# Kernel tuning notes

Measured on AMD Instinct MI355X. Metric: run time of the kernel, lower is better.

Reference implementation:

```python
"""Two layers of a chunk-causal hybrid streaming-encoder trunk.

Each layer is one sandwich-normalised mixer sub-layer:
    h = RMSNorm_pre(x)
    z = h @ W_in   (one combined projection; columns partitioned among all mixers)
    A: banded chunk attention (own chunk + 8 previous chunks of 64 frames) with a
       learned per-head relative-position bias indexed by clipped distance,
       times a SiLU gate path
    B: short gated conv  B * dwconv3_causal(C * h_b), times a SiLU gate path
    C: chunked gMLP spatial gating  u * (W_s LN(v) + b) over 128-frame chunks,
       W_s lower-triangular per channel group, times a SiLU gate path
    each branch -> D_MODEL via its own projection, merged by per-channel sigmoid
    gates computed from h, then one output projection W_out
    x <- x + RMSNorm_post(merged @ W_out)
Input  x: (BATCH, SEQ, D_MODEL) float32; per-layer parameters stacked over DEPTH.
Output: (BATCH, SEQ, D_MODEL).
"""
import jax, jax.numpy as jnp
from jax import lax
import numpy as np

D_MODEL = 2048
BATCH = 8
SEQ = 2048
DEPTH = 2

CHUNK = 64
N_PREV_CHUNKS = 8
BAND = (N_PREV_CHUNKS + 1) * CHUNK

D_ATT = D_MODEL // 2
N_HEADS_A = 16
HEAD_DIM_A = D_ATT // N_HEADS_A
MAX_REL = 256
N_REL = CHUNK + MAX_REL

D_CONV = D_MODEL // 2
CONV_WIDTH = 3

D_SGU = D_MODEL // 2
SGU_CHUNK = 128
N_GROUPS_C = 8
GROUP_CH = D_SGU // N_GROUPS_C

N_BRANCH = 3
EPS = 1e-6
NEG_INF = -1e30

SPLIT_SIZES = (D_ATT, D_ATT, D_ATT, D_ATT,
               D_CONV, D_CONV, D_CONV, D_CONV,
               D_SGU, D_SGU, D_SGU,
               N_BRANCH * D_MODEL)
IN_COLS = sum(SPLIT_SIZES)


def _rms_norm(x, g):
    xf = x.astype(jnp.float32)
    r = lax.rsqrt(jnp.mean(xf * xf, axis=-1, keepdims=True) + EPS)
    return (xf * r * g.astype(jnp.float32)).astype(x.dtype)


def _layer_norm(x, g, b):
    xf = x.astype(jnp.float32)
    mu = jnp.mean(xf, axis=-1, keepdims=True)
    var = jnp.mean(jnp.square(xf - mu), axis=-1, keepdims=True)
    y = (xf - mu) * lax.rsqrt(var + EPS) * g.astype(jnp.float32) + b.astype(jnp.float32)
    return y.astype(x.dtype)


def _band_bias(rel_bias):
    q_idx = jnp.arange(CHUNK)[:, None]
    k_idx = jnp.arange(BAND)[None, :]
    dist = q_idx + N_PREV_CHUNKS * CHUNK - k_idx
    idx = jnp.clip(dist, -(CHUNK - 1), MAX_REL) + (CHUNK - 1)
    return rel_bias[:, idx].astype(jnp.float32)


def _chunk_band_attention(q, k, v, rel_bias):
    b, s, h, dh = q.shape
    n_chunks = s // CHUNK
    pad = N_PREV_CHUNKS * CHUNK
    kp = jnp.pad(k, ((0, 0), (pad, 0), (0, 0), (0, 0)))
    vp = jnp.pad(v, ((0, 0), (pad, 0), (0, 0), (0, 0)))
    qc = q.reshape(b, n_chunks, CHUNK, h, dh).transpose(1, 0, 2, 3, 4)
    bias = _band_bias(rel_bias)
    scale = HEAD_DIM_A ** -0.5
    k_off = jnp.arange(BAND)

    def one_chunk(args):
        c, qb = args
        start = c * CHUNK
        kb = lax.dynamic_slice_in_dim(kp, start, BAND, axis=1)
        vb = lax.dynamic_slice_in_dim(vp, start, BAND, axis=1)
        sc = jnp.einsum('bqhd,bkhd->bhqk', qb, kb).astype(jnp.float32) * scale + bias
        valid = (start - pad + k_off) >= 0
        sc = jnp.where(valid[None, None, None, :], sc, NEG_INF)
        p = jax.nn.softmax(sc, axis=-1).astype(vb.dtype)
        return jnp.einsum('bhqk,bkhd->bqhd', p, vb)

    out = lax.map(one_chunk, (jnp.arange(n_chunks), qc))
    return out.transpose(1, 0, 2, 3, 4).reshape(b, s, h * dh)


def _causal_dwconv(x, w):
    return lax.conv_general_dilated(
        x, w[:, None, :].astype(x.dtype), window_strides=(1,),
        padding=[(CONV_WIDTH - 1, 0)], dimension_numbers=('NWC', 'WIO', 'NWC'),
        feature_group_count=x.shape[-1])


def _spatial_gating(u, v, ln_g, ln_b, sp_w, sp_b):
    b, s, _ = v.shape
    vn = _layer_norm(v, ln_g, ln_b)
    vg = vn.reshape(b, s // SGU_CHUNK, SGU_CHUNK, N_GROUPS_C, GROUP_CH)
    mask = jnp.tril(jnp.ones((SGU_CHUNK, SGU_CHUNK), dtype=sp_w.dtype))
    mixed = jnp.einsum('gts,bnsgc->bntgc', sp_w * mask, vg)
    mixed = mixed + sp_b.T[None, None, :, :, None]
    return u * mixed.reshape(b, s, D_SGU)


def _layer(x, pre_g, w_in, rel_bias, conv_w, ln_g, ln_b, sp_w, sp_b,
           w_a, w_b, w_c, w_out, post_g):
    b, s, _ = x.shape
    h = _rms_norm(x, pre_g)
    z = h @ w_in
    points = [int(p) for p in np.cumsum(SPLIT_SIZES)[:-1]]
    (q, k, v, g_a, gate_bb, gate_cc, h_b, g_b,
     u, v_c, g_c, m) = jnp.split(z, points, axis=-1)

    heads = lambda t: t.reshape(b, s, N_HEADS_A, HEAD_DIM_A)
    o_a = _chunk_band_attention(heads(q), heads(k), heads(v), rel_bias)
    y_a = (o_a * jax.nn.silu(g_a)) @ w_a

    o_b = gate_bb * _causal_dwconv(gate_cc * h_b, conv_w)
    y_b = (o_b * jax.nn.silu(g_b)) @ w_b

    o_c = _spatial_gating(jax.nn.gelu(u), jax.nn.gelu(v_c), ln_g, ln_b, sp_w, sp_b)
    y_c = (o_c * jax.nn.silu(g_c)) @ w_c

    gts = jax.nn.sigmoid(m.astype(jnp.float32)).astype(x.dtype)
    gt_a, gt_b, gt_c = jnp.split(gts, N_BRANCH, axis=-1)
    merged = gt_a * y_a + gt_b * y_b + gt_c * y_c
    y = merged @ w_out
    return x + _rms_norm(y, post_g)


def setup_inputs(seed: int = 0) -> dict:
    key = jax.random.key(seed)
    ks = jax.random.split(key, 16)
    L = DEPTH
    nrm = lambda k, shape, sc: jax.random.normal(k, shape, jnp.float32) * sc
    return {
        "x": nrm(ks[0], (BATCH, SEQ, D_MODEL), 1.0),
        "pre_norm": 1.0 + nrm(ks[1], (L, D_MODEL), 0.02),
        "w_in": nrm(ks[2], (L, D_MODEL, IN_COLS), D_MODEL ** -0.5),
        "rel_bias": nrm(ks[3], (L, N_HEADS_A, N_REL), 0.2),
        "conv_w": nrm(ks[4], (L, CONV_WIDTH, D_CONV), 0.5),
        "sgu_ln_g": 1.0 + nrm(ks[5], (L, D_SGU), 0.02),
        "sgu_ln_b": nrm(ks[6], (L, D_SGU), 0.02),
        "spatial_w": nrm(ks[7], (L, N_GROUPS_C, SGU_CHUNK, SGU_CHUNK), SGU_CHUNK ** -0.5),
        "spatial_b": 1.0 + nrm(ks[8], (L, N_GROUPS_C, SGU_CHUNK), 0.1),
        "w_branch_a": nrm(ks[9], (L, D_ATT, D_MODEL), D_ATT ** -0.5),
        "w_branch_b": nrm(ks[10], (L, D_CONV, D_MODEL), D_CONV ** -0.5),
        "w_branch_c": nrm(ks[11], (L, D_SGU, D_MODEL), D_SGU ** -0.5),
        "w_out": nrm(ks[12], (L, D_MODEL, D_MODEL), D_MODEL ** -0.5),
        "post_norm": 1.0 + nrm(ks[13], (L, D_MODEL), 0.02),
    }


def reference(x, pre_norm, w_in, rel_bias, conv_w, sgu_ln_g, sgu_ln_b,
              spatial_w, spatial_b, w_branch_a, w_branch_b, w_branch_c,
              w_out, post_norm):
    for i in range(DEPTH):
        x = _layer(x, pre_norm[i], w_in[i], rel_bias[i], conv_w[i],
                   sgu_ln_g[i], sgu_ln_b[i], spatial_w[i], spatial_b[i],
                   w_branch_a[i], w_branch_b[i], w_branch_c[i],
                   w_out[i], post_norm[i])
    return x
```

## Files before the change

### kernel.hip

```cpp
#include <hip/hip_runtime.h>
#include <hip/hip_cooperative_groups.h>
#include <cstdio>
#include <cstdint>
namespace cg = cooperative_groups;

#define LAS __attribute__((address_space(3)))
typedef unsigned short bf16_t;
typedef short bf16x8 __attribute__((ext_vector_type(8)));
typedef float f32x4 __attribute__((ext_vector_type(4)));
typedef float f32x2 __attribute__((ext_vector_type(2)));
typedef float f32x16 __attribute__((ext_vector_type(16)));
typedef unsigned u32x4 __attribute__((ext_vector_type(4)));
typedef unsigned u32x2 __attribute__((ext_vector_type(2)));
typedef __bf16 bf16x2_t __attribute__((ext_vector_type(2)));
typedef int i32x4 __attribute__((ext_vector_type(4)));

#ifndef MK_N_LAUNCHES
#define MK_N_LAUNCHES 1
#endif

constexpr int MT = 16384;
constexpr int SEQ = 2048;
constexpr int DM = 2048;
constexpr int NIN = 17408;
constexpr int DH = 1024;
constexpr int NREL = 320;
constexpr int PT = MT + 64;
constexpr float LOG2E = 1.4426950408889634f;
constexpr float QSCALE = 0.125f * LOG2E;
constexpr float EPSN = 1e-6f;
constexpr int NBF = 8 * 1024; constexpr int NI8 = NIN - NBF;

constexpr size_t MiB = 1u << 20;
constexpr size_t WS_WIN = 2 * MiB;
constexpr size_t WS_WBR = 138 * MiB;
constexpr size_t WS_WOUT = 162 * MiB;
constexpr size_t WS_H = 178 * MiB;
constexpr size_t WS_SEG = 242 * MiB;
constexpr size_t WS_GATES = 594 * MiB;
constexpr size_t WS_O = 786 * MiB;
constexpr size_t WS_SGUW = 882 * MiB;
constexpr size_t WS_VT = 884 * MiB;
constexpr size_t WS_VCT = 918 * MiB;
constexpr size_t WS_H8 = 952 * MiB;
constexpr size_t WS_W8 = 984 * MiB;
constexpr size_t WS_HS = 1020 * MiB;
constexpr size_t WS_END = 1021 * MiB;
constexpr size_t WS_COLMAX = 16384;
constexpr size_t SEGB = 32 * MiB;
constexpr size_t WS_MERGED16 = WS_SEG + 4 * SEGB;
constexpr size_t WS_Y = WS_SEG + 6 * SEGB;

constexpr int LDS_BYTES = 163840;

__device__ __forceinline__ unsigned pk2(float lo, float hi) { f32x2 v = {lo, hi}; bf16x2_t b = __builtin_convertvector(v, bf16x2_t); return __builtin_bit_cast(unsigned, b); }
__device__ __forceinline__ unsigned q8x4(float a, float b, float c, float d) {
    const int ia = (int)__builtin_rintf(a), ib = (int)__builtin_rintf(b), ic = (int)__builtin_rintf(c), id = (int)__builtin_rintf(d);
    return (unsigned)(ia & 0xff) | ((unsigned)(ib & 0xff) << 8) | ((unsigned)(ic & 0xff) << 16) | ((unsigned)id << 24); }
__device__ __forceinline__ float bflo(unsigned u) { return __uint_as_float(u << 16); }
__device__ __forceinline__ float bfhi(unsigned u) { return __uint_as_float(u & 0xffff0000u); }
__device__ __forceinline__ float fast_sigmoid(float w) { return __builtin_amdgcn_rcpf(1.0f + __builtin_amdgcn_exp2f(-w * LOG2E)); }
__device__ __forceinline__ float wave_sum(float v) {
#pragma unroll
    for (int o = 1; o < 64; o <<= 1) v += __shfl_xor(v, o);
    return v;
}
#define MFMA32(a, b, c) __builtin_amdgcn_mfma_f32_32x32x16_bf16((a), (b), (c), 0, 0, 0)

namespace pg8 {
constexpr int BM = 256, BK = 64, HALF = 128, HTB = HALF * BK * 2, STAGE_BYTES = 8 * HTB, NXCD = 8, WGM = 8;
__device__ __forceinline__ int lds_byte(int r, int c) { const int st = (r >> 4) * 2 + (c >> 5), rr = r & 15, cc = c & 31, ob = rr * 64 + cc * 2; return st * 1024 + (ob ^ (((ob >> 9) & 1) << 5)); }
__device__ __forceinline__ void stage_rc(int b, int& R, int& C) { const int st = b / 1024, sb = b % 1024, swz = sb ^ (((sb >> 9) & 1) << 5); R = (st >> 1) * 16 + swz / 64; C = (st & 1) * 32 + (swz % 64) / 2; }
__device__ __forceinline__ int perm32(int rho) { const int n = rho >> 4, i = rho & 15; return 8 * (i >> 2) + 4 * n + (i & 3); }

struct Unit { int pm, pn, z; };
struct Gemm { const bf16_t* A; const bf16_t* Bt; int M, N, K; size_t zA, zB; };

template <int NZ> struct TileOrder {
    int nM, nN, nwg, G, c, wgm;
    __device__ void init(int M, int N, int G_, int c_, int wgm_ = WGM) { nM = M / BM; nN = N / BM; nwg = nM * nN; G = G_; c = c_; wgm = wgm_; }
    __device__ bool next(int i, Unit& u) const {
        const int ti = i / NZ; u.z = i - ti * NZ;
        const long L = (long)ti * G + c; if (L >= nwg) return false;
        int wgid = (int)L; { const int q = nwg / NXCD, r = nwg % NXCD, xcd = wgid % NXCD, off = wgid / NXCD; wgid = (xcd < r ? xcd * (q + 1) : r * (q + 1) + (xcd - r) * q) + off; }
        const int nig = wgm * nN, gid = wgid / nig, fm = gid * wgm, gsz = (nM - fm) < wgm ? (nM - fm) : wgm;
        u.pm = fm + ((wgid % nig) % gsz); u.pn = (wgid % nig) / gsz; return true;
    }
};


template <int MODE> __device__ __forceinline__ f32x2 act2(f32x2 v, float sc) {
    if constexpr (MODE == 0) return v * sc;
    f32x2 t;
    if constexpr (MODE == 2) { const f32x2 x2 = v * v; t = v * (x2 * (-0.10294325f) + (-2.3022082f)); }
    else t = v * (-LOG2E);
    if constexpr (MODE == 3) { t.x = fminf(t.x, 20.f); t.y = fminf(t.y, 20.f); }
    f32x2 d; d.x = __builtin_amdgcn_exp2f(t.x); d.y = __builtin_amdgcn_exp2f(t.y);
    d = d + 1.0f;
    f32x2 r; r.x = __builtin_amdgcn_rcpf(d.x); r.y = __builtin_amdgcn_rcpf(d.y);
    if constexpr (MODE == 3) return r;
    return v * r;
}
template <int MODE, bool TR, bool I8 = false>
__device__ __forceinline__ void epi_in_tile(const f32x4 (&acc)[2][2][4][2], bf16_t* __restrict__ base, int ldc, int row0, int col0, float sc,
                                            const float* __restrict__ hs = nullptr, const float* __restrict__ cmx = nullptr) {
    f32x4 cs[2][2];
    if constexpr (I8) {
#pragma unroll
        for (int bj = 0; bj < 2; ++bj) { cs[bj][0] = *(const f32x4*)(cmx + bj * HALF) * (1.f / 127.f); cs[bj][1] = *(const f32x4*)(cmx + bj * HALF + 4) * (1.f / 127.f); }
    }
#pragma unroll
    for (int ai = 0; ai < 2; ++ai)
#pragma unroll
        for (int m = 0; m < 4; ++m) {
            const int row = row0 + ai * HALF + m * 16;
            float rs = 1.f; if constexpr (I8) rs = hs[row];
#pragma unroll
            for (int bj = 0; bj < 2; ++bj) {
                f32x4 a0 = acc[ai][bj][m][0], a1 = acc[ai][bj][m][1];
                if constexpr (I8) { const i32x4 i0 = __builtin_bit_cast(i32x4, a0), i1 = __builtin_bit_cast(i32x4, a1);
                    a0 = (f32x4){(float)i0[0], (float)i0[1], (float)i0[2], (float)i0[3]} * rs * cs[bj][0];
                    a1 = (f32x4){(float)i1[0], (float)i1[1], (float)i1[2], (float)i1[3]} * rs * cs[bj][1]; }
                const f32x2 p0 = act2<MODE>((f32x2){a0[0], a0[1]}, sc), p1 = act2<MODE>((f32x2){a0[2], a0[3]}, sc);
                const f32x2 p2 = act2<MODE>((f32x2){a1[0], a1[1]}, sc), p3 = act2<MODE>((f32x2){a1[2], a1[3]}, sc);
                u32x4 w; w.x = pk2(p0.x, p0.y); w.y = pk2(p1.x, p1.y); w.z = pk2(p2.x, p2.y); w.w = pk2(p3.x, p3.y);
                if constexpr (!TR) {
                    *(u32x4*)(base + (size_t)row * ldc + col0 + bj * HALF) = w;
                } else {
                    bf16_t* tp = base + (size_t)(col0 + bj * HALF) * PT + row;
                    tp[0 * (size_t)PT] = (bf16_t)(w.x & 0xffffu); tp[1 * (size_t)PT] = (bf16_t)(w.x >> 16);
                    tp[2 * (size_t)PT] = (bf16_t)(w.y & 0xffffu); tp[3 * (size_t)PT] = (bf16_t)(w.y >> 16);
                    tp[4 * (size_t)PT] = (bf16_t)(w.z & 0xffffu); tp[5 * (size_t)PT] = (bf16_t)(w.z >> 16);
                    tp[6 * (size_t)PT] = (bf16_t)(w.w & 0xffffu); tp[7 * (size_t)PT] = (bf16_t)(w.w >> 16);
                }
            }
        }
}
struct EpiIn {
    static constexpr bool PERM = true;
    unsigned char* seg;
    bf16_t* gates;
    bf16_t* vt; bf16_t* vct;
    __device__ __forceinline__ bool reset(const Unit&) const { return true; }
    __device__ __forceinline__ void operator()(const f32x4 (&acc)[2][2][4][2], const Unit& u, int wr, int wc, int fr, int fq) const {
        const int colt = u.pn * BM;
        const int row0 = u.pm * BM + wr * 64 + fr;
        const int lc = wc * 32 + 8 * fq;
        const int s = colt >> 10; const int col0 = (colt & 1023) + lc;
        bf16_t* base = (bf16_t*)(seg + (size_t)s * SEGB);
        if (s == 3 || s == 7) epi_in_tile<1, false>(acc, base, DH, row0, col0, 1.f);
        else if (s == 2) epi_in_tile<0, true>(acc, vt, 0, row0, col0, 1.f);
        else epi_in_tile<0, false>(acc, base, DH, row0, col0, s == 0 ? QSCALE : 1.f);
    }
};

struct EpiIn8 {
    static constexpr bool PERM = true;
    unsigned char* seg; bf16_t* gates; bf16_t* vct; const float* hs; const float* colmax;
    __device__ __forceinline__ bool reset(const Unit&) const { return true; }
    __device__ __forceinline__ void operator()(const f32x4 (&acc)[2][2][4][2], const Unit& u, int wr, int wc, int fr, int fq) const {
        const int colt = NBF + u.pn * BM;
        const int row0 = u.pm * BM + wr * 64 + fr;
        const int lc = wc * 32 + 8 * fq;
        const float* cmx = colmax + u.pn * BM + lc;
        if (colt >= 11 * DH) { epi_in_tile<3, false, true>(acc, gates, 3 * DM, row0, colt - 11 * DH + lc, 1.f, hs, cmx); return; }
        const int s = colt >> 10; const int col0 = (colt & 1023) + lc;
        bf16_t* base = (bf16_t*)(seg + (size_t)s * SEGB);
        if (s == 10) epi_in_tile<1, false, true>(acc, base, DH, row0, col0, 1.f, hs, cmx);
        else if (s == 9) epi_in_tile<2, true, true>(acc, vct, 0, row0, col0, 1.f, hs, cmx);
        else epi_in_tile<2, false, true>(acc, base, DH, row0, col0, 1.f, hs, cmx);
    }
};

struct EpiPlain {
    static constexpr bool PERM = true;
    bf16_t* O; int ldc;
    __device__ __forceinline__ bool reset(const Unit&) const { return true; }
    __device__ __forceinline__ void operator()(const f32x4 (&acc)[2][2][4][2], const Unit& u, int wr, int wc, int fr, int fq) const {
        const int row0 = u.pm * BM + wr * 64 + fr, col0 = u.pn * BM + wc * 32 + 8 * fq;
#pragma unroll
        for (int ai = 0; ai < 2; ++ai)
#pragma unroll
            for (int m = 0; m < 4; ++m) { bf16_t* rowp = O + (size_t)(row0 + ai * HALF + m * 16) * ldc + col0;
#pragma unroll
                for (int bj = 0; bj < 2; ++bj) { const f32x4 v0 = acc[ai][bj][m][0], v1 = acc[ai][bj][m][1];
                    u32x4 w; w.x = pk2(v0[0], v0[1]); w.y = pk2(v0[2], v0[3]); w.z = pk2(v1[0], v1[1]); w.w = pk2(v1[2], v1[3]);
                    *(u32x4*)(rowp + bj * HALF) = w; } }
    }
};

struct EpiMerge {
    static constexpr bool PERM = true;
    const bf16_t* __restrict__ gates; bf16_t* __restrict__ out;
    __device__ __forceinline__ bool reset(const Unit& u) const { return u.z == 2; }
    __device__ __forceinline__ void operator()(f32x4 (&acc)[2][2][4][2], const Unit& u, int wr, int wc, int fr, int fq) const {
        const int row0 = u.pm * BM + wr * 64 + fr, col0 = u.pn * BM + wc * 32 + 8 * fq;
        const int z = u.z;
        const bf16_t* gz = gates + (size_t)row0 * (3 * DM) + z * DM + col0;
        if (z < 2) {
#pragma unroll
            for (int ai = 0; ai < 2; ++ai) {
                u32x4 gn[4][2], gd[4][2];
#pragma unroll
                for (int m = 0; m < 4; ++m)
#pragma unroll
                    for (int bj = 0; bj < 2; ++bj) { const bf16_t* p = gz + (size_t)(ai * HALF + m * 16) * (3 * DM) + bj * HALF; gn[m][bj] = *(const u32x4*)p; gd[m][bj] = *(const u32x4*)(p + DM); }
#pragma unroll
                for (int m = 0; m < 4; ++m)
#pragma unroll
                    for (int bj = 0; bj < 2; ++bj) {
                        const u32x4 a = gn[m][bj], d = gd[m][bj];
                        f32x4& v0 = acc[ai][bj][m][0]; f32x4& v1 = acc[ai][bj][m][1];
                        v0[0] *= bflo(a.x) * __builtin_amdgcn_rcpf(bflo(d.x)); v0[1] *= bfhi(a.x) * __builtin_amdgcn_rcpf(bfhi(d.x));
                        v0[2] *= bflo(a.y) * __builtin_amdgcn_rcpf(bflo(d.y)); v0[3] *= bfhi(a.y) * __builtin_amdgcn_rcpf(bfhi(d.y));
                        v1[0] *= bflo(a.z) * __builtin_amdgcn_rcpf(bflo(d.z)); v1[1] *= bfhi(a.z) * __builtin_amdgcn_rcpf(bfhi(d.z));
                        v1[2] *= bflo(a.w) * __builtin_amdgcn_rcpf(bflo(d.w)); v1[3] *= bfhi(a.w) * __builtin_amdgcn_rcpf(bfhi(d.w));
                    }
            }
        } else {
#pragma unroll
            for (int ai = 0; ai < 2; ++ai) {
                u32x4 gn[4][2];
#pragma unroll
                for (int m = 0; m < 4; ++m)
#pragma unroll
                    for (int bj = 0; bj < 2; ++bj) gn[m][bj] = *(const u32x4*)(gz + (size_t)(ai * HALF + m * 16) * (3 * DM) + bj * HALF);
#pragma unroll
                for (int m = 0; m < 4; ++m)
#pragma unroll
                    for (int bj = 0; bj < 2; ++bj) {
                        const u32x4 a = gn[m][bj];
                        const f32x4 v0 = acc[ai][bj][m][0], v1 = acc[ai][bj][m][1];
                        u32x4 w; w.x = pk2(v0[0] * bflo(a.x), v0[1] * bfhi(a.x)); w.y = pk2(v0[2] * bflo(a.y), v0[3] * bfhi(a.y));
                        w.z = pk2(v1[0] * bflo(a.z), v1[1] * bfhi(a.z)); w.w = pk2(v1[2] * bflo(a.w), v1[3] * bfhi(a.w));
                        *(u32x4*)(out + (size_t)(row0 + ai * HALF + m * 16) * DM + col0 + bj * HALF) = w;
                    }
            }
        }
    }
};

template <class Epi, class Sched, bool ALIGN_EPI, bool I8 = false>
__device__ __forceinline__ void gemm_phase(LAS unsigned char* lds, const Gemm g, const Sched& S, const Epi& E) {
    const int tid = threadIdx.x, wid = __builtin_amdgcn_readfirstlane(tid >> 6), lane = tid & 63, wr = wid >> 2, wc = wid & 3, fr = lane & 15, fq = lane >> 4;
    const int K = g.K, nt = K / BK;
    unsigned voffA[2], voffB[2];
#pragma unroll
    for (int i = 0; i < 2; ++i) { int R, C; stage_rc(tid * 16 + i * 8192, R, C); const int Rb = Epi::PERM ? ((R & ~31) + perm32(R & 31)) : R;
        voffA[i] = (unsigned)(R * K + C) * 2u; voffB[i] = (unsigned)(Rb * K + C) * 2u; }
    const size_t kstep = (size_t)(BK * 2);
    const size_t hstep = (size_t)HALF * K * 2;
    const size_t tstep = 2 * hstep;
    const unsigned ldsw = (unsigned)wid * 1024u;
    const int aoff = lds_byte(wr * 64 + fr, fq * 8), boff = lds_byte(wc * 32 + fr, fq * 8);
#define PG8_SA(b, h) (((b) * 2 + (h)) * HTB)
#define PG8_SB(b, h) ((4 + (b) * 2 + (h)) * HTB)
#define PG8_STAGE(bufoff, gbase, voff) do { _Pragma("unroll") for (int _i = 0; _i < 2; ++_i) \
        __builtin_amdgcn_global_load_lds((const unsigned*)((const char*)(gbase) + (voff)[_i]), (LAS unsigned*)(lds + (bufoff) + ldsw + _i * 8192), 16, 0, 0); } while (0)
#define PG8_LDA(dst, b, h) do { _Pragma("unroll") for (int m = 0; m < 4; ++m) _Pragma("unroll") for (int k = 0; k < 2; ++k) dst[m][k] = *(const LAS bf16x8*)(lds + PG8_SA(b, h) + aoff + m * 2048 + k * 1024); } while (0)
#define PG8_LDB(dst, b, h) do { _Pragma("unroll") for (int n = 0; n < 2; ++n) _Pragma("unroll") for (int k = 0; k < 2; ++k) dst[n][k] = *(const LAS bf16x8*)(lds + PG8_SB(b, h) + boff + n * 2048 + k * 1024); } while (0)
#define PG8_MMA(ai, bj, At, Bt) do { __builtin_amdgcn_s_setprio(1); _Pragma("unroll") for (int m = 0; m < 4; ++m) _Pragma("unroll") for (int n = 0; n < 2; ++n) _Pragma("unroll") for (int k = 0; k < 2; ++k) { \
        if constexpr (I8) acc[ai][bj][m][n] = __builtin_bit_cast(f32x4, __builtin_amdgcn_mfma_i32_16x16x64_i8(__builtin_bit_cast(i32x4, Bt[n][k]), __builtin_bit_cast(i32x4, At[m][k]), __builtin_bit_cast(i32x4, acc[ai][bj][m][n]), 0, 0, 0)); \
        else acc[ai][bj][m][n] = __builtin_amdgcn_mfma_f32_16x16x32_bf16(Bt[n][k], At[m][k], acc[ai][bj][m][n], 0, 0, 0); } __builtin_amdgcn_s_setprio(0); } while (0)
#define PG8_WAIT_V(n) asm volatile("s_waitcnt vmcnt(" #n ")" ::: "memory")
#define PG8_WAIT_L(n) asm volatile("s_waitcnt lgkmcnt(" #n ")" ::: "memory")
#define PG8_BAR __builtin_amdgcn_s_barrier()
#define PG8_SCHED __builtin_amdgcn_sched_barrier(0)
    Unit cur, nxt; int ui = 0;
    if (!S.next(0, cur)) return;
    f32x4 acc[2][2][4][2];
#pragma unroll
    for (int a = 0; a < 2; ++a)
#pragma unroll
        for (int b = 0; b < 2; ++b)
#pragma unroll
            for (int m = 0; m < 4; ++m)
#pragma unroll
                for (int n = 0; n < 2; ++n) acc[a][b][m][n] = (f32x4){0.f, 0.f, 0.f, 0.f};
    bf16x8 At[4][2], B0[2][2], B1[2][2];
    const char* cA = (const char*)g.A + (size_t)cur.z * g.zA + (size_t)cur.pm * tstep; const char* cB = (const char*)g.Bt + (size_t)cur.z * g.zB + (size_t)cur.pn * tstep;
    PG8_STAGE(PG8_SB(0, 0), cB, voffB); PG8_STAGE(PG8_SB(0, 1), cB + hstep, voffB); PG8_STAGE(PG8_SA(0, 0), cA, voffA); PG8_STAGE(PG8_SA(0, 1), cA + hstep, voffA);
    if (wr == 1) PG8_BAR;
    PG8_WAIT_V(2); PG8_BAR;
    PG8_STAGE(PG8_SB(1, 0), cB + kstep, voffB); PG8_STAGE(PG8_SA(1, 0), cA + kstep, voffA); PG8_STAGE(PG8_SB(1, 1), cB + hstep + kstep, voffB);
    PG8_WAIT_V(6); PG8_BAR;
    for (;;) {
        const bool has_next = S.next(ui + 1, nxt);
        const char* nA = has_next ? (const char*)g.A + (size_t)nxt.z * g.zA + (size_t)nxt.pm * tstep : cA;
        const char* nB = has_next ? (const char*)g.Bt + (size_t)nxt.z * g.zB + (size_t)nxt.pn * tstep : cB;
        for (int t = 0; t < nt; t += 2) {
            const bool last = (t == nt - 2);
            const char* a1 = cA + (size_t)(t + 1) * kstep;
            const char* a2 = last ? nA : cA + (size_t)(t + 2) * kstep; const char* b2 = last ? nB : cB + (size_t)(t + 2) * kstep;
            const char* a3 = a2 + kstep; const char* b3 = b2 + kstep;
            PG8_LDB(B0, 0, 0); PG8_LDB(B1, 0, 1); PG8_SCHED; PG8_LDA(At, 0, 0); PG8_STAGE(PG8_SA(1, 1), a1 + hstep, voffA);
            PG8_WAIT_V(8); PG8_WAIT_L(0); PG8_BAR; PG8_MMA(0, 0, At, B0); PG8_MMA(0, 1, At, B1); PG8_BAR; PG8_SCHED;
            PG8_LDA(At, 0, 1); PG8_STAGE(PG8_SB(0, 0), b2, voffB); PG8_STAGE(PG8_SB(0, 1), b2 + hstep, voffB); PG8_STAGE(PG8_SA(0, 0), a2, voffA);
            PG8_WAIT_V(8); PG8_WAIT_L(0); PG8_BAR; PG8_MMA(1, 0, At, B0); PG8_MMA(1, 1, At, B1); PG8_BAR; PG8_SCHED;
            PG8_LDB(B0, 1, 0); PG8_LDB(B1, 1, 1); PG8_SCHED; PG8_LDA(At, 1, 0); PG8_STAGE(PG8_SA(0, 1), a2 + hstep, voffA);
            PG8_WAIT_V(8); PG8_WAIT_L(0); PG8_BAR; PG8_MMA(0, 0, At, B0); PG8_MMA(0, 1, At, B1); PG8_BAR; PG8_SCHED;
            PG8_LDA(At, 1, 1); PG8_STAGE(PG8_SB(1, 0), b3, voffB); PG8_STAGE(PG8_SB(1, 1), b3 + hstep, voffB); PG8_STAGE(PG8_SA(1, 0), a3, voffA);
            PG8_WAIT_V(8); PG8_WAIT_L(0); PG8_BAR; PG8_MMA(1, 0, At, B0); PG8_MMA(1, 1, At, B1); PG8_BAR; PG8_SCHED;
        }
        if constexpr (ALIGN_EPI) { if (wr == 0) PG8_BAR; }
        E(acc, cur, wr, wc, fr, fq);
        if (!has_next) break;
        if (E.reset(cur)) {
#pragma unroll
        for (int a = 0; a < 2; ++a)
#pragma unroll
            for (int b = 0; b < 2; ++b)
#pragma unroll
                for (int m = 0; m < 4; ++m)
#pragma unroll
                    for (int n = 0; n < 2; ++n) acc[a][b][m][n] = (f32x4){0.f, 0.f, 0.f, 0.f};
        }
        cur = nxt; cA = nA; cB = nB; ++ui;
        if constexpr (ALIGN_EPI) { if (wr == 1) PG8_BAR; }
    }
    PG8_WAIT_V(0);
    if constexpr (!ALIGN_EPI) { if (wr == 0) PG8_BAR; }
    PG8_BAR;
#undef PG8_SA
#undef PG8_SB
#undef PG8_STAGE
#undef PG8_LDA
#undef PG8_LDB
#undef PG8_MMA
#undef PG8_WAIT_V
#undef PG8_WAIT_L
#undef PG8_BAR
#undef PG8_SCHED
}
}

#define GAS __attribute__((address_space(1)))
#define RLX_AGENT __ATOMIC_RELAXED, __HIP_MEMORY_SCOPE_AGENT
#define XB_TMO      128
#define XB_XCNT(j)  (256  + 64 * (j))
#define XB_XSUB(j)  (1280 + 64 * (j))
#define XB_XGEN(j)  (2304 + 64 * (j))
#define XB_TOP      3328
#define XB_TOPGEN   3392
#define XCD_BAR_WORDS 3456
#define XB_SPIN_CAP (1u << 18)

__device__ __forceinline__ unsigned xb_ld(unsigned* p)              { return __hip_atomic_load(p, __ATOMIC_RELAXED, __HIP_MEMORY_SCOPE_AGENT); }
__device__ __forceinline__ unsigned xb_add(unsigned* p, unsigned v) { return __hip_atomic_fetch_add(p, v, __ATOMIC_RELAXED, __HIP_MEMORY_SCOPE_AGENT); }
__device__ __forceinline__ unsigned xb_xcc_id() { return (unsigned)__builtin_amdgcn_s_getreg((3 << 11) | 20) & 0xFu; }
#define XB_SPIN(cond, bar) do { unsigned _sp = 0; while (cond) { __builtin_amdgcn_s_sleep(1); \
    if ((++_sp & 255u) == 0u) { if (xb_ld(&(bar)[XB_TMO])) break; if (_sp > XB_SPIN_CAP) { atomicAdd(&(bar)[XB_TMO], 1u); break; } } } } while (0)

struct XcdBarrier {
    unsigned* bar; unsigned x;
    volatile LAS unsigned* st;
};

__device__ __forceinline__ XcdBarrier xcd_barrier_post(unsigned* bar, volatile LAS unsigned* st) {
    XcdBarrier b; b.bar = bar; b.x = xb_xcc_id(); b.st = st;
    if (threadIdx.x == 0) (void)xb_add(&bar[XB_XCNT(b.x)], 1u);
    return b;
}
__device__ __forceinline__ void xcd_barrier_complete(unsigned* bar, unsigned x, unsigned& nloc, unsigned& nx) {
    const unsigned G = gridDim.x * gridDim.y * gridDim.z;
    unsigned sum, cnt, mine, sp = 0u;
    for (;;) {
        sum = 0u; cnt = 0u; mine = 0u;
#pragma unroll
        for (unsigned j = 0; j < 16; ++j) { const unsigned c = xb_ld(&bar[XB_XCNT(j)]); sum += c; cnt += (c > 0u) ? 1u : 0u; mine = (j == x) ? c : mine; }
        if (sum == G) break;
        __builtin_amdgcn_s_sleep(1);
        if ((++sp & 255u) == 0u) { if (xb_ld(&bar[XB_TMO])) break; if (sp > XB_SPIN_CAP) { atomicAdd(&bar[XB_TMO], 1u); break; } }
    }
    nloc = mine > 0u ? mine : 1u; nx = cnt > 0u ? cnt : 1u;
}

__device__ __forceinline__ void xcd_barrier(const XcdBarrier& b) {
    asm volatile("s_waitcnt vmcnt(0)" ::: "memory");
    __syncthreads();
    if (threadIdx.x == 0) {
        unsigned* bar = b.bar;
        __builtin_amdgcn_s_waitcnt(0);
        unsigned nloc = b.st[0], nx = b.st[1];
        if (nloc == 0u) { xcd_barrier_complete(bar, b.x, nloc, nx); b.st[0] = nloc; b.st[1] = nx; }
        const unsigned old = xb_add(&bar[XB_XSUB(b.x)], 1u);
        const unsigned gen = old / nloc;
        if (old + 1u == (gen + 1u) * nloc) {
            __builtin_amdgcn_fence(__ATOMIC_RELEASE, "agent");
            asm volatile("s_waitcnt vmcnt(0)" ::: "memory");
            const unsigned og = xb_add(&bar[XB_TOP], 1u);
            const unsigned tg = og / nx;
            if (og + 1u == (tg + 1u) * nx) xb_add(&bar[XB_TOPGEN], 1u);
            else XB_SPIN(xb_ld(&bar[XB_TOPGEN]) == tg, bar);
            __builtin_amdgcn_fence(__ATOMIC_ACQUIRE, "agent");
            xb_add(&bar[XB_XGEN(b.x)], 1u);
            asm volatile("s_waitcnt vmcnt(0)" ::: "memory");
        } else {
            XB_SPIN(xb_ld(&bar[XB_XGEN(b.x)]) == gen, bar);
            __builtin_amdgcn_fence(__ATOMIC_ACQUIRE, "agent");
            asm volatile("s_waitcnt vmcnt(0)" ::: "memory");
        }
    }
    __syncthreads();
}

__device__ __forceinline__ void transpose_item(const float* __restrict__ W, int K, int N, bf16_t* __restrict__ WT, LAS float* scr, int kb, int nb, int lane) {
    const int k0 = 64 * kb, n0 = 32 * nb;
    float tv[32];
#pragma unroll
    for (int i = 0; i < 32; ++i) { const int kk = 2 * i + (lane >> 5); tv[i] = W[(size_t)(k0 + kk) * N + n0 + (lane & 31)]; }
#pragma unroll
    for (int i = 0; i < 32; ++i) { const int kk = 2 * i + (lane >> 5); scr[kk * 33 + (lane & 31)] = tv[i]; }
    asm volatile("s_waitcnt lgkmcnt(0)" ::: "memory");
    const int c = lane & 7;
#pragma unroll
    for (int j = 0; j < 4; ++j) { const int n = (lane >> 3) + 8 * j; const LAS float* s = scr + (8 * c) * 33 + n;
        u32x4 o; o.x = pk2(s[0 * 33], s[1 * 33]); o.y = pk2(s[2 * 33], s[3 * 33]); o.z = pk2(s[4 * 33], s[5 * 33]); o.w = pk2(s[6 * 33], s[7 * 33]);
        *(u32x4*)(WT + (size_t)(n0 + n) * K + k0 + 8 * c) = o; }
    asm volatile("s_waitcnt lgkmcnt(0)" ::: "memory");
}

__device__ __forceinline__ void quant_cols_unit(const float* __restrict__ W, unsigned char* __restrict__ W8, float* __restrict__ colmax, int cb, LAS unsigned char* lds, int tid) {
    const int lane = tid & 63, w = __builtin_amdgcn_readfirstlane(tid >> 6);
    const int n0 = NBF + 32 * cb;
    LAS float* scr = (LAS float*)(lds + w * 16384);
    LAS float* pm = (LAS float*)(lds + 131072);
    float tv[4][32];
#pragma unroll
    for (int q = 0; q < 4; ++q) { const int k0 = 64 * (w + 8 * q);
#pragma unroll
        for (int i = 0; i < 32; ++i) { const int kk = 2 * i + (lane >> 5); tv[q][i] = W[(size_t)(k0 + kk) * NIN + n0 + (lane & 31)]; } }
    float mx = 0.f;
#pragma unroll
    for (int q = 0; q < 4; ++q)
#pragma unroll
        for (int i = 0; i < 32; ++i) mx = fmaxf(mx, fabsf(tv[q][i]));
    mx = fmaxf(mx, __shfl_xor(mx, 32));
    if (lane < 32) pm[w * 32 + lane] = mx;
    __syncthreads();
    float cm = 0.f;
#pragma unroll
    for (int ww = 0; ww < 8; ++ww) cm = fmaxf(cm, pm[ww * 32 + (lane & 31)]);
    if (w == 0 && lane < 32) colmax[n0 - NBF + lane] = cm;
    const float qs = 127.f / fmaxf(cm, 1e-30f);
    const int n = lane >> 1, kh = (lane & 1) * 32;
#pragma unroll
    for (int q = 0; q < 4; ++q) { const int k0 = 64 * (w + 8 * q);
#pragma unroll
        for (int i = 0; i < 32; ++i) { const int kk = 2 * i + (lane >> 5); scr[kk * 33 + (lane & 31)] = tv[q][i] * qs; }
        asm volatile("s_waitcnt lgkmcnt(0)" ::: "memory");
        const LAS float* s = scr + kh * 33 + n;
        u32x4 o0, o1;
        o0.x = q8x4(s[0 * 33], s[1 * 33], s[2 * 33], s[3 * 33]);     o0.y = q8x4(s[4 * 33], s[5 * 33], s[6 * 33], s[7 * 33]);
        o0.z = q8x4(s[8 * 33], s[9 * 33], s[10 * 33], s[11 * 33]);   o0.w = q8x4(s[12 * 33], s[13 * 33], s[14 * 33], s[15 * 33]);
        o1.x = q8x4(s[16 * 33], s[17 * 33], s[18 * 33], s[19 * 33]); o1.y = q8x4(s[20 * 33], s[21 * 33], s[22 * 33], s[23 * 33]);
        o1.z = q8x4(s[24 * 33], s[25 * 33], s[26 * 33], s[27 * 33]); o1.w = q8x4(s[28 * 33], s[29 * 33], s[30 * 33], s[31 * 33]);
        unsigned char* dst = W8 + (size_t)(n0 - NBF + n) * DM + k0 + kh;
        *(u32x4*)dst = o0; *(u32x4*)(dst + 16) = o1;
        asm volatile("s_waitcnt lgkmcnt(0)" ::: "memory");
    }
    __syncthreads();
}

template <bool HAS_Y, bool WRITE_H>
__device__ __forceinline__ void row_pass(const float* __restrict__ xin, const bf16_t* __restrict__ Y, const float* __restrict__ post_g, float* xout,
                                         const float* __restrict__ pre_g, bf16_t* __restrict__ H, unsigned char* __restrict__ H8, float* __restrict__ HS, int gw, int NGW, int lane) {
    for (int row = gw; row < MT; row += NGW) {
        float xv[4][8];
#pragma unroll
        for (int j = 0; j < 4; ++j) { const int col = (j * 64 + lane) * 8; const f32x4 a = *(const f32x4*)(xin + (size_t)row * DM + col), b = *(const f32x4*)(xin + (size_t)row * DM + col + 4);
#pragma unroll
            for (int e = 0; e < 4; ++e) { xv[j][e] = a[e]; xv[j][4 + e] = b[e]; } }
        if constexpr (HAS_Y) {
            float yv[4][8]; float ss = 0.f;
#pragma unroll
            for (int j = 0; j < 4; ++j) { const int col = (j * 64 + lane) * 8; const u32x4 w = *(const u32x4*)(Y + (size_t)row * DM + col);
                yv[j][0] = bflo(w.x); yv[j][1] = bfhi(w.x); yv[j][2] = bflo(w.y); yv[j][3] = bfhi(w.y); yv[j][4] = bflo(w.z); yv[j][5] = bfhi(w.z); yv[j][6] = bflo(w.w); yv[j][7] = bfhi(w.w);
#pragma unroll
                for (int e = 0; e < 8; ++e) ss += yv[j][e] * yv[j][e]; }
            const float r = 1.0f / sqrtf(wave_sum(ss) * (1.0f / DM) + EPSN);
#pragma unroll
            for (int j = 0; j < 4; ++j) { const int col = (j * 64 + lane) * 8; const f32x4 ga = *(const f32x4*)(post_g + col), gb = *(const f32x4*)(post_g + col + 4);
#pragma unroll
                for (int e = 0; e < 4; ++e) { xv[j][e] += yv[j][e] * r * ga[e]; xv[j][4 + e] += yv[j][4 + e] * r * gb[e]; }
                *(f32x4*)(xout + (size_t)row * DM + col) = (f32x4){xv[j][0], xv[j][1], xv[j][2], xv[j][3]};
                *(f32x4*)(xout + (size_t)row * DM + col + 4) = (f32x4){xv[j][4], xv[j][5], xv[j][6], xv[j][7]}; }
        }
        if constexpr (WRITE_H) {
            float ss = 0.f;
#pragma unroll
            for (int j = 0; j < 4; ++j)
#pragma unroll
                for (int e = 0; e < 8; ++e) ss += xv[j][e] * xv[j][e];
            const float r = 1.0f / sqrtf(wave_sum(ss) * (1.0f / DM) + EPSN);
            float amax = 0.f;
#pragma unroll
            for (int j = 0; j < 4; ++j) { const int col = (j * 64 + lane) * 8; const f32x4 ga = *(const f32x4*)(pre_g + col), gb = *(const f32x4*)(pre_g + col + 4);
#pragma unroll
                for (int e = 0; e < 4; ++e) { xv[j][e] *= r * ga[e]; xv[j][4 + e] *= r * gb[e]; amax = fmaxf(amax, fmaxf(fabsf(xv[j][e]), fabsf(xv[j][4 + e]))); }
                u32x4 w; w.x = pk2(xv[j][0], xv[j][1]); w.y = pk2(xv[j][2], xv[j][3]); w.z = pk2(xv[j][4], xv[j][5]); w.w = pk2(xv[j][6], xv[j][7]);
                *(u32x4*)(H + (size_t)row * DM + col) = w; }
#pragma unroll
            for (int o = 1; o < 64; o <<= 1) amax = fmaxf(amax, __shfl_xor(amax, o));
            amax = fmaxf(amax, 1e-20f);
            const float qs = 127.f / amax;
            if (lane == 0) HS[row] = amax * (1.f / 127.f);
#pragma unroll
            for (int j = 0; j < 4; ++j) { const int col = (j * 64 + lane) * 8;
                u32x2 w8; w8.x = q8x4(xv[j][0] * qs, xv[j][1] * qs, xv[j][2] * qs, xv[j][3] * qs); w8.y = q8x4(xv[j][4] * qs, xv[j][5] * qs, xv[j][6] * qs, xv[j][7] * qs);
                *(u32x2*)(H8 + (size_t)row * DM + col) = w8; }
        }
    }
}

constexpr int ATP = 144;
constexpr int ATT_WAVE_LDS = 2 * 64 * ATP;
#define ATT_BAR() asm volatile("s_waitcnt lgkmcnt(0)\n\ts_barrier" ::: "memory")
__device__ __forceinline__ void attn_item(const bf16_t* __restrict__ Q, const bf16_t* __restrict__ Kb, const bf16_t* __restrict__ VT, const bf16_t* __restrict__ GA,
                                          bf16_t* __restrict__ OA, const LAS float* btab, LAS unsigned char* pl  , int b, int c, int h, int half, int lane) {
    const int r = lane & 31, hh = lane >> 5;
    const int rl = lane >> 3, cl = lane & 7;
    const int tokq = b * SEQ + c * 64 + half * 32;
    const int qloc = half * 32 + r;
    const int pr = (r & ~12) | ((r & 4) << 1) | ((r & 8) >> 1);
    const int jmin = c >= 8 ? 0 : 8 - c;
    const int tk0 = b * SEQ + (c - 8 + jmin) * 64;
    const bf16_t* tg = half ? VT + (size_t)(h * 64 + rl) * PT + tk0 + cl * 8 : Kb + (size_t)(tk0 + rl) * DH + h * 64 + cl * 8;
    const size_t rstep = half ? (size_t)8 * PT : (size_t)8 * DH;
    const size_t tstep = half ? (size_t)64 : (size_t)64 * DH;
    const int stoff = (half ? 64 * ATP : 0) + rl * ATP + cl * 16;
    u32x4 tr[8];
#pragma unroll
    for (int i = 0; i < 8; ++i) tr[i] = *(const u32x4*)(tg + i * rstep);
    bf16x8 qf[4];
    { const bf16_t* qp = Q + (size_t)(tokq + r) * DH + h * 64 + 8 * hh;
#pragma unroll
      for (int d0 = 0; d0 < 4; ++d0) qf[d0] = *(const bf16x8*)(qp + d0 * 16); }
// ... 370 lines not shown
```

Measured before the change: 2.813 ms.

## Store gate denominators instead of sigmoids and pipeline merge-epilogue gate loads

The input-projection epilogue now stores 1+exp(-x) for the branch-gate columns instead of the sigmoid, folding the -log2e factor into the int8 column scale. This drops the reciprocal there, and the merge epilogue inverts the ratio so only the final gate needs a reciprocal. The merge epilogue for the first two branches also loads gate data in double-buffered quarter slices and interleaves loads with multiplies, which cuts live registers and overlaps global loads with ALU work. Storing 1+exp in bf16 and clamping the exponent at 20 changes rounding slightly near saturated gates.

Result: no change. 2.804 ms, median of 2 (-0.3%).

```diff
diff --git a/kernel.hip b/kernel.hip
--- a/kernel.hip
+++ b/kernel.hip
@@ -91,6 +91,7 @@
 
 template <int MODE> __device__ __forceinline__ f32x2 act2(f32x2 v, float sc) {
     if constexpr (MODE == 0) return v * sc;
+    if constexpr (MODE == 5) { f32x2 d; d.x = __builtin_amdgcn_exp2f(fminf(v.x, 20.f)); d.y = __builtin_amdgcn_exp2f(fminf(v.y, 20.f)); return d + 1.0f; }
     f32x2 t;
     if constexpr (MODE == 2) { const f32x2 x2 = v * v; t = v * (x2 * (-0.10294325f) + (-2.3022082f)); }
     else t = v * (-LOG2E);
@@ -107,7 +108,7 @@
     f32x4 cs[2][2];
     if constexpr (I8) {
 #pragma unroll
-        for (int bj = 0; bj < 2; ++bj) { cs[bj][0] = *(const f32x4*)(cmx + bj * HALF) * (1.f / 127.f); cs[bj][1] = *(const f32x4*)(cmx + bj * HALF + 4) * (1.f / 127.f); }
+        for (int bj = 0; bj < 2; ++bj) { constexpr float kq = (MODE == 5 ? -LOG2E : 1.f) / 127.f; cs[bj][0] = *(const f32x4*)(cmx + bj * HALF) * kq; cs[bj][1] = *(const f32x4*)(cmx + bj * HALF + 4) * kq; }
     }
 #pragma unroll
     for (int ai = 0; ai < 2; ++ai)
@@ -163,7 +164,7 @@
         const int row0 = u.pm * BM + wr * 64 + fr;
         const int lc = wc * 32 + 8 * fq;
         const float* cmx = colmax + u.pn * BM + lc;
-        if (colt >= 11 * DH) { epi_in_tile<3, false, true>(acc, gates, 3 * DM, row0, colt - 11 * DH + lc, 1.f, hs, cmx); return; }
+        if (colt >= 11 * DH) { epi_in_tile<5, false, true>(acc, gates, 3 * DM, row0, colt - 11 * DH + lc, 1.f, hs, cmx); return; }
         const int s = colt >> 10; const int col0 = (colt & 1023) + lc;
         bf16_t* base = (bf16_t*)(seg + (size_t)s * SEGB);
         if (s == 10) epi_in_tile<1, false, true>(acc, base, DH, row0, col0, 1.f, hs, cmx);
@@ -198,25 +199,23 @@
         const int z = u.z;
         const bf16_t* gz = gates + (size_t)row0 * (3 * DM) + z * DM + col0;
         if (z < 2) {
-#pragma unroll
-            for (int ai = 0; ai < 2; ++ai) {
-                u32x4 gn[4][2], gd[4][2];
-#pragma unroll
-                for (int m = 0; m < 4; ++m)
-#pragma unroll
-                    for (int bj = 0; bj < 2; ++bj) { const bf16_t* p = gz + (size_t)(ai * HALF + m * 16) * (3 * DM) + bj * HALF; gn[m][bj] = *(const u32x4*)p; gd[m][bj] = *(const u32x4*)(p + DM); }
-#pragma unroll
-                for (int m = 0; m < 4; ++m)
-#pragma unroll
-                    for (int bj = 0; bj < 2; ++bj) {
-                        const u32x4 a = gn[m][bj], d = gd[m][bj];
-                        f32x4& v0 = acc[ai][bj][m][0]; f32x4& v1 = acc[ai][bj][m][1];
-                        v0[0] *= bflo(a.x) * __builtin_amdgcn_rcpf(bflo(d.x)); v0[1] *= bfhi(a.x) * __builtin_amdgcn_rcpf(bfhi(d.x));
-                        v0[2] *= bflo(a.y) * __builtin_amdgcn_rcpf(bflo(d.y)); v0[3] *= bfhi(a.y) * __builtin_amdgcn_rcpf(bfhi(d.y));
-                        v1[0] *= bflo(a.z) * __builtin_amdgcn_rcpf(bflo(d.z)); v1[1] *= bfhi(a.z) * __builtin_amdgcn_rcpf(bfhi(d.z));
-                        v1[2] *= bflo(a.w) * __builtin_amdgcn_rcpf(bflo(d.w)); v1[3] *= bfhi(a.w) * __builtin_amdgcn_rcpf(bfhi(d.w));
-                    }
-            }
+            u32x4 gn[2][2][2], gd[2][2][2];
+#define MRG_LOAD(b, s) do { _Pragma("unroll") for (int mm = 0; mm < 2; ++mm) _Pragma("unroll") for (int bj = 0; bj < 2; ++bj) { \
+                const bf16_t* p = gz + (size_t)(((b) >> 1) * HALF + (2 * ((b) & 1) + mm) * 16) * (3 * DM) + bj * HALF; gn[s][mm][bj] = *(const u32x4*)p; gd[s][mm][bj] = *(const u32x4*)(p + DM); } } while (0)
+#define MRG_APPLY(b, s) do { _Pragma("unroll") for (int mm = 0; mm < 2; ++mm) _Pragma("unroll") for (int bj = 0; bj < 2; ++bj) { \
+                const u32x4 a = gn[s][mm][bj], d = gd[s][mm][bj]; \
+                f32x4& v0 = acc[(b) >> 1][bj][2 * ((b) & 1) + mm][0]; f32x4& v1 = acc[(b) >> 1][bj][2 * ((b) & 1) + mm][1]; \
+                v0[0] *= bflo(d.x) * __builtin_amdgcn_rcpf(bflo(a.x)); v0[1] *= bfhi(d.x) * __builtin_amdgcn_rcpf(bfhi(a.x)); \
+                v0[2] *= bflo(d.y) * __builtin_amdgcn_rcpf(bflo(a.y)); v0[3] *= bfhi(d.y) * __builtin_amdgcn_rcpf(bfhi(a.y)); \
+                v1[0] *= bflo(d.z) * __builtin_amdgcn_rcpf(bflo(a.z)); v1[1] *= bfhi(d.z) * __builtin_amdgcn_rcpf(bfhi(a.z)); \
+                v1[2] *= bflo(d.w) * __builtin_amdgcn_rcpf(bflo(a.w)); v1[3] *= bfhi(d.w) * __builtin_amdgcn_rcpf(bfhi(a.w)); } } while (0)
+            MRG_LOAD(0, 0); MRG_LOAD(1, 1);
+            MRG_APPLY(0, 0); MRG_LOAD(2, 0);
+            MRG_APPLY(1, 1); MRG_LOAD(3, 1);
+            MRG_APPLY(2, 0);
+            MRG_APPLY(3, 1);
+#undef MRG_LOAD
+#undef MRG_APPLY
         } else {
 #pragma unroll
             for (int ai = 0; ai < 2; ++ai) {
@@ -231,8 +230,8 @@
                     for (int bj = 0; bj < 2; ++bj) {
                         const u32x4 a = gn[m][bj];
                         const f32x4 v0 = acc[ai][bj][m][0], v1 = acc[ai][bj][m][1];
-                        u32x4 w; w.x = pk2(v0[0] * bflo(a.x), v0[1] * bfhi(a.x)); w.y = pk2(v0[2] * bflo(a.y), v0[3] * bfhi(a.y));
-                        w.z = pk2(v1[0] * bflo(a.z), v1[1] * bfhi(a.z)); w.w = pk2(v1[2] * bflo(a.w), v1[3] * bfhi(a.w));
+                        u32x4 w; w.x = pk2(v0[0] * __builtin_amdgcn_rcpf(bflo(a.x)), v0[1] * __builtin_amdgcn_rcpf(bfhi(a.x))); w.y = pk2(v0[2] * __builtin_amdgcn_rcpf(bflo(a.y)), v0[3] * __builtin_amdgcn_rcpf(bfhi(a.y)));
+                        w.z = pk2(v1[0] * __builtin_amdgcn_rcpf(bflo(a.z)), v1[1] * __builtin_amdgcn_rcpf(bfhi(a.z))); w.w = pk2(v1[2] * __builtin_amdgcn_rcpf(bflo(a.w)), v1[3] * __builtin_amdgcn_rcpf(bfhi(a.w)));
                         *(u32x4*)(out + (size_t)(row0 + ai * HALF + m * 16) * DM + col0 + bj * HALF) = w;
                     }
             }
```
